# Optimization experiments

Measured on AMD Instinct MI355X. Metric: run time of the kernel, lower is better.

The kernel has to match this reference:

```python
import jax, jax.numpy as jnp
from jax import lax

D_MODEL = 1024
BATCH = 32
SEQ = 256
DEPTH = 2
DEC_BATCH = 8
DEC_SEQ = 1024
PAST_LEN = 256

GRID_W = 64
Q_BLOCK = 128
CHUNK = 128
HEAD_DIM = 64
ATTN_W = D_MODEL // 2
N_HEADS = ATTN_W // HEAD_DIM
N_KV_HEADS = N_HEADS // 4
KV_W = N_KV_HEADS * HEAD_DIM
LRU_W = D_MODEL // 4
LRU_BLOCKS = 4
LRU_BW = LRU_W // LRU_BLOCKS
CONV_W = 4
RG_C = 8.0
MLP_W = D_MODEL // 4
MLP_GROUPS = 4
MLP_GW = MLP_W // MLP_GROUPS
MIX_W = ATTN_W + LRU_W + MLP_W
IN_W = ATTN_W + 2 * KV_W + 2 * LRU_W + 2 * MLP_W
SPLITS = (ATTN_W, ATTN_W + KV_W, ATTN_W + 2 * KV_W,
          ATTN_W + 2 * KV_W + LRU_W, ATTN_W + 2 * KV_W + 2 * LRU_W)
D_FF = 4 * D_MODEL
ROPE_THETA = 10000.0
ALPHA = (2 * DEPTH) ** 0.25
BETA = (8 * DEPTH) ** -0.25
EPS = 1e-6


def _layernorm(x, g, b):
    xf = x.astype(jnp.float32)
    mu = jnp.mean(xf, -1, keepdims=True)
    var = jnp.mean(jnp.square(xf - mu), -1, keepdims=True)
    return ((xf - mu) * lax.rsqrt(var + EPS) * g + b).astype(x.dtype)


def _rmsnorm(x, g):
    xf = x.astype(jnp.float32)
    return (xf * lax.rsqrt(jnp.mean(xf * xf, -1, keepdims=True) + EPS) * g).astype(x.dtype)


def _axial_rope(x):
    L = x.shape[1]
    rows = L // GRID_W
    pos_row = jnp.repeat(jnp.arange(rows), GRID_W).astype(jnp.float32)
    pos_col = jnp.tile(jnp.arange(GRID_W), rows).astype(jnp.float32)
    n_f = HEAD_DIM // 4
    inv = ROPE_THETA ** (-jnp.arange(n_f, dtype=jnp.float32) / n_f)
    ang = jnp.concatenate([pos_row[:, None] * inv, pos_col[:, None] * inv], -1)
    cos = jnp.cos(ang)[None, :, None, :]
    sin = jnp.sin(ang)[None, :, None, :]
    x1 = x[..., 0::2].astype(jnp.float32)
    x2 = x[..., 1::2].astype(jnp.float32)
    o = jnp.stack([x1 * cos - x2 * sin, x1 * sin + x2 * cos], -1)
    return o.reshape(x.shape).astype(x.dtype)


def _block_attention(q, k, v):
    B, Lq = q.shape[:2]
    G = N_HEADS // N_KV_HEADS
    nb = Lq // Q_BLOCK
    qb = q.reshape(B, nb, Q_BLOCK, N_KV_HEADS, G, HEAD_DIM).transpose(1, 0, 2, 3, 4, 5)
    scale = HEAD_DIM ** -0.5

    def one_block(qblk):
        s = jnp.einsum('bqkgd,btkd->bkgqt', qblk, k).astype(jnp.float32) * scale
        p = jax.nn.softmax(s, axis=-1).astype(v.dtype)
        return jnp.einsum('bkgqt,btkd->bqkgd', p, v)

    o = lax.map(one_block, qb)
    return o.transpose(1, 0, 2, 3, 4, 5).reshape(B, Lq, ATTN_W)


def _dwconv(x, w, b):
    L = x.shape[1]
    left = (CONV_W - 1) // 2
    right = CONV_W - 1 - left
    xp = jnp.pad(x, ((0, 0), (left, right), (0, 0)))
    return sum(xp[:, j:j + L] * w[j] for j in range(CONV_W)) + b


def _rglru_dir(x, wa, ba, wx, bx, lam, h0):
    B, L, _ = x.shape
    xb = x.reshape(B, L, LRU_BLOCKS, LRU_BW)
    r = jax.nn.sigmoid((jnp.einsum('blnc,ncd->blnd', xb, wa).reshape(B, L, LRU_W) + ba).astype(jnp.float32))
    i = jax.nn.sigmoid((jnp.einsum('blnc,ncd->blnd', xb, wx).reshape(B, L, LRU_W) + bx).astype(jnp.float32))
    log_a = -RG_C * jax.nn.softplus(-lam.astype(jnp.float32)) * r
    a = jnp.exp(log_a)
    u = jnp.sqrt(-jnp.expm1(2.0 * log_a)) * i * x.astype(jnp.float32)

    def combine(e1, e2):
        a1, b1 = e1
        a2, b2 = e2
        return a1 * a2, a2 * b1 + b2

    A, Bc = lax.associative_scan(combine, (a, u), axis=1)
    h = A * h0.astype(jnp.float32)[:, None, :] + Bc
    return h, h[:, -1]


def _rglru_bidir(x, lp, h0):
    hf, sf = _rglru_dir(x, lp['wa'][0], lp['ba'][0], lp['wx'][0], lp['bx'][0], lp['lam'][0], h0[:, 0])
    hb, sb = _rglru_dir(jnp.flip(x, 1), lp['wa'][1], lp['ba'][1], lp['wx'][1], lp['bx'][1],
                        lp['lam'][1], h0[:, 1])
    y = (hf + jnp.flip(hb, 1)).astype(x.dtype)
    return y, jnp.stack([sf, sb], 1).astype(x.dtype)


def _chunk_gmlp(zm, lp):
    z = jax.nn.gelu(zm)
    u, v = z[..., :MLP_W], z[..., MLP_W:]
    v = _layernorm(v, lp['mlp_g'], lp['mlp_b'])
    B, L, _ = v.shape
    vb = v.reshape(B, L // CHUNK, CHUNK, MLP_GROUPS, MLP_GW)
    s = jnp.einsum('gpq,bnqgc->bnpgc', lp['ws'], vb) + lp['bs'].T[None, None, :, :, None]
    return u * s.reshape(B, L, MLP_W)


def _mixer(h, lp, ctx):
    B, L, _ = h.shape
    z = h @ lp['w_in']
    q, k, v, xr, gr, zm = jnp.split(z, SPLITS, axis=-1)
    q = _rmsnorm(q.reshape(B, L, N_HEADS, HEAD_DIM), lp['q_g'])
    k = _rmsnorm(k.reshape(B, L, N_KV_HEADS, HEAD_DIM), lp['k_g'])
    v = v.reshape(B, L, N_KV_HEADS, HEAD_DIM)
    if ctx is None:
        attn = _block_attention(q, k, v)
        h0 = jnp.zeros((B, 2, LRU_W), h.dtype)
    else:
        ck, cv, cs = ctx
        keys = jnp.concatenate([ck, _axial_rope(k)], axis=1)
        vals = jnp.concatenate([cv, v], axis=1)
        attn = _block_attention(_axial_rope(q), keys, vals)
        h0 = cs
    xc = _dwconv(xr, lp['conv_w'], lp['conv_b'])
    y_lru, s_fin = _rglru_bidir(xc, lp, h0)
    y_lru = y_lru * jax.nn.gelu(gr)
    y_mlp = _chunk_gmlp(zm, lp)
    out = jnp.concatenate([attn, y_lru, y_mlp], axis=-1) @ lp['w_out']
    return out, k, v, s_fin


def _layer(x, mod, lp, ctx):
    sh1, sc1, g1, sh2, sc2, g2 = jnp.split(mod, 6, axis=-1)
    out, k, v, s = _mixer(x * (1 + sc1) + sh1, lp, ctx)
    x = _layernorm(ALPHA * x + g1 * out, lp['ln1_g'], lp['ln1_b'])
    hff = x * (1 + sc2) + sh2
    f = jnp.square(jax.nn.relu(hff @ lp['w_ff1'] + lp['b_ff1'])) @ lp['w_ff2'] + lp['b_ff2']
    x = _layernorm(ALPHA * x + g2 * f, lp['ln2_g'], lp['ln2_b'])
    return x, k, v, s


def setup_inputs(seed: int = 0) -> dict:
    key = jax.random.key(seed)
    ks = jax.random.split(key, 40)
    nrm = lambda i, shape, s: jax.random.normal(ks[i], shape, jnp.float32) * s
    a8 = jax.random.uniform(ks[20], (DEPTH, 2, LRU_W), jnp.float32, 0.9, 0.999)
    sig = a8 ** (1.0 / RG_C)
    lam = jnp.log(sig) - jnp.log1p(-sig)
    return {
        "x_prompt": nrm(0, (BATCH, SEQ, D_MODEL), 1.0),
        "x_sample": nrm(1, (DEC_BATCH, DEC_SEQ, D_MODEL), 1.0),
        "c": nrm(2, (DEC_BATCH, D_MODEL), 1.0),
        "cache_k": nrm(3, (DEC_BATCH, DEPTH, PAST_LEN, N_KV_HEADS, HEAD_DIM), 1.0),
        "cache_v": nrm(4, (DEC_BATCH, DEPTH, PAST_LEN, N_KV_HEADS, HEAD_DIM), 1.0),
        "state_lru": nrm(5, (DEC_BATCH, DEPTH, 2, LRU_W), 0.5),
        "c_ctx": nrm(6, (D_MODEL,), 1.0),
        "w_ada": nrm(7, (DEPTH, D_MODEL, 6 * D_MODEL), 0.5 * D_MODEL ** -0.5),
        "b_ada": nrm(8, (DEPTH, 6 * D_MODEL), 0.02),
        "w_in": nrm(9, (DEPTH, D_MODEL, IN_W), D_MODEL ** -0.5),
        "q_norm_g": 1.0 + nrm(10, (DEPTH, HEAD_DIM), 0.02),
        "k_norm_g": 1.0 + nrm(11, (DEPTH, HEAD_DIM), 0.02),
        "conv_w": nrm(12, (DEPTH, CONV_W, LRU_W), CONV_W ** -0.5),
        "conv_b": nrm(13, (DEPTH, LRU_W), 0.02),
        "lru_wa": nrm(14, (DEPTH, 2, LRU_BLOCKS, LRU_BW, LRU_BW), LRU_BW ** -0.5),
        "lru_ba": nrm(15, (DEPTH, 2, LRU_W), 0.02),
        "lru_wx": nrm(16, (DEPTH, 2, LRU_BLOCKS, LRU_BW, LRU_BW), LRU_BW ** -0.5),
        "lru_bx": nrm(17, (DEPTH, 2, LRU_W), 0.02),
        "lru_lam": lam,
        "mlp_norm_g": 1.0 + nrm(18, (DEPTH, MLP_W), 0.02),
        "mlp_norm_b": nrm(19, (DEPTH, MLP_W), 0.02),
        "mlp_ws": nrm(21, (DEPTH, MLP_GROUPS, CHUNK, CHUNK), 0.5 * CHUNK ** -0.5),
        "mlp_bs": 1.0 + nrm(22, (DEPTH, MLP_GROUPS, CHUNK), 0.02),
        "w_out": nrm(23, (DEPTH, MIX_W, D_MODEL), BETA * MIX_W ** -0.5),
        "ln1_g": 1.0 + nrm(24, (DEPTH, D_MODEL), 0.02),
        "ln1_b": nrm(25, (DEPTH, D_MODEL), 0.02),
        "w_ff1": nrm(26, (DEPTH, D_MODEL, D_FF), D_MODEL ** -0.5),
        "b_ff1": nrm(27, (DEPTH, D_FF), 0.02),
        "w_ff2": nrm(28, (DEPTH, D_FF, D_MODEL), BETA * D_FF ** -0.5),
        "b_ff2": nrm(29, (DEPTH, D_MODEL), 0.02),
        "ln2_g": 1.0 + nrm(30, (DEPTH, D_MODEL), 0.02),
        "ln2_b": nrm(31, (DEPTH, D_MODEL), 0.02),
    }


def reference(x_prompt, x_sample, c, cache_k, cache_v, state_lru, c_ctx, w_ada, b_ada, w_in,
              q_norm_g, k_norm_g, conv_w, conv_b, lru_wa, lru_ba, lru_wx, lru_bx, lru_lam,
              mlp_norm_g, mlp_norm_b, mlp_ws, mlp_bs, w_out, ln1_g, ln1_b, w_ff1, b_ff1,
              w_ff2, b_ff2, ln2_g, ln2_b):
    y_prompt = x_prompt
    y_sample = x_sample
    new_k, new_v, new_s = [], [], []
    for l in range(DEPTH):
        lp = dict(w_in=w_in[l], q_g=q_norm_g[l], k_g=k_norm_g[l], conv_w=conv_w[l], conv_b=conv_b[l],
                  wa=lru_wa[l], ba=lru_ba[l], wx=lru_wx[l], bx=lru_bx[l], lam=lru_lam[l],
                  mlp_g=mlp_norm_g[l], mlp_b=mlp_norm_b[l], ws=mlp_ws[l], bs=mlp_bs[l],
                  w_out=w_out[l], ln1_g=ln1_g[l], ln1_b=ln1_b[l], w_ff1=w_ff1[l], b_ff1=b_ff1[l],
                  w_ff2=w_ff2[l], b_ff2=b_ff2[l], ln2_g=ln2_g[l], ln2_b=ln2_b[l])
        mod_ctx = (jax.nn.silu(c_ctx) @ w_ada[l] + b_ada[l])[None, None, :]
        mod_lat = (jax.nn.silu(c) @ w_ada[l] + b_ada[l])[:, None, :]
        y_prompt, k_l, v_l, s_l = _layer(y_prompt, mod_ctx, lp, None)
        new_k.append(k_l)
        new_v.append(v_l)
        new_s.append(s_l)
        y_sample, _, _, _ = _layer(y_sample, mod_lat, lp,
                                   (cache_k[:, l], cache_v[:, l], state_lru[:, l]))
    new_cache_k = jnp.stack(new_k, axis=1)
    new_cache_v = jnp.stack(new_v, axis=1)
    new_state_lru = jnp.stack(new_s, axis=1)
    return (y_prompt, y_sample, new_cache_k, new_cache_v, new_state_lru)
```

## Files before the change

### kernel.hip

```cpp
#include <hip/hip_runtime.h>
#include <hip/hip_cooperative_groups.h>
#include <cstdio>
#include <cstdint>
namespace cg = cooperative_groups;

#ifndef MULTI_LAUNCH
#define MULTI_LAUNCH 0
#endif

typedef unsigned short bf16_t;
using bf16x8 = __attribute__((ext_vector_type(8))) short;
using f32x4 = __attribute__((ext_vector_type(4))) float;
#define DEV __device__ __forceinline__
#define VTID ((int)(threadIdx.x & 255))
#define VBID ((int)(blockIdx.x * 2 + (threadIdx.x >> 8)))
#define VNB ((int)(gridDim.x * 2))

constexpr int MT = 16384;
constexpr int NPHASE = 18;
constexpr size_t OFF_YK = 16777216, OFF_YV = OFF_YK + 2097152, OFF_ST = OFF_YV + 2097152;
constexpr float ALPHA = 1.41421356237f;
constexpr float QSCALE = 0.125f * 1.4426950408889634f;
constexpr int SMEM_BYTES = 131072;

struct Params {
  const float *x_prompt, *x_sample, *c, *cache_k, *cache_v, *state_lru, *c_ctx, *w_ada, *b_ada, *w_in,
      *q_g, *k_g, *conv_w, *conv_b, *lru_wa, *lru_ba, *lru_wx, *lru_bx, *lru_lam, *mlp_g, *mlp_b, *mlp_ws, *mlp_bs,
      *w_out, *ln1_g, *ln1_b, *w_ff1, *b_ff1, *w_ff2, *b_ff2, *ln2_g, *ln2_b;
  float* out;
  bf16_t *wt_in, *wt_out, *wt_ff1, *wt_ff2, *wt_lru;
  float *mod, *rope, *cdec;
  bf16_t *abuf;
  bf16_t *zf;
  float *au;
  bf16_t *kb_lat, *vt_lat;
  bf16_t *kb_ctx, *vt_ctx;
  unsigned *bar;
  float *rstat;
};

union U8 { uint4 u; bf16x8 v; bf16_t h[8]; unsigned w[4]; };

DEV float bf2f(bf16_t h) { return __uint_as_float(((unsigned)h) << 16); }
DEV bf16_t f2bf(float f) { unsigned u = __float_as_uint(f); u += 0x7fffu + ((u >> 16) & 1u); return (bf16_t)(u >> 16); }
DEV unsigned pack2(float a, float b) { unsigned r; asm volatile("v_cvt_pk_bf16_f32 %0, %1, %2" : "=v"(r) : "v"(a), "v"(b)); return r; }
DEV float gelu_t(float x) { float y = 0.7978845608028654f * (x + 0.044715f * x * x * x); float t = 1.f - 2.f * __builtin_amdgcn_rcpf(1.f + __expf(2.f * y)); return 0.5f * x * (1.f + t); }
DEV float sigmoidf_(float x) { return __builtin_amdgcn_rcpf(1.f + __expf(-x)); }
DEV int cond_of(int m) { return m < 8192 ? 0 : 1 + ((m - 8192) >> 10); }
DEV f32x4 mfma16(bf16x8 a, bf16x8 b, f32x4 c) { return __builtin_amdgcn_mfma_f32_16x16x32_bf16(a, b, c, 0, 0, 0); }
DEV float wave_sum(float v) {
#pragma unroll
  for (int o = 32; o >= 1; o >>= 1) v += __shfl_xor(v, o);
  return v;
}

DEV void transpose_tile(const float* __restrict__ src, bf16_t* __restrict__ dst, int lds_, int ldd, char* smem) {
  float* T = (float*)smem;
  const int tid = VTID;
#pragma unroll
  for (int i = 0; i < 4; ++i) {
    int k = (tid >> 4) + 16 * i, n4 = (tid & 15) * 4;
    float4 v = *(const float4*)(src + (size_t)k * lds_ + n4);
    T[k * 65 + n4 + 0] = v.x; T[k * 65 + n4 + 1] = v.y; T[k * 65 + n4 + 2] = v.z; T[k * 65 + n4 + 3] = v.w;
  }
  __syncthreads();
#pragma unroll
  for (int i = 0; i < 2; ++i) {
    int n = (tid >> 3) + 32 * i, k8 = (tid & 7) * 8;
    U8 o;
#pragma unroll
    for (int j = 0; j < 4; ++j) o.w[j] = pack2(T[(k8 + 2 * j) * 65 + n], T[(k8 + 2 * j + 1) * 65 + n]);
    *(uint4*)(dst + (size_t)n * ldd + k8) = o.u;
  }
  __syncthreads();
}
DEV void transpose_w(const float* __restrict__ W, bf16_t* __restrict__ Wt, int K, int N, int tk, int tn, char* smem) {
  transpose_tile(W + (size_t)(tk * 64) * N + tn * 64, Wt + (size_t)(tn * 64) * K + tk * 64, N, K, smem);
}

DEV void tr_desc(const Params& p, int t, const float*& src, int& lds_, bf16_t*& dst, int& ldd) {
  if (t < 2 * 2768) {
    const int l = t / 2768, r = t % 2768;
    const float* W; bf16_t* Wt; int K, N, tk, tn;
    if (r < 448) { W = p.w_in + (size_t)l * 1024 * 1792; Wt = p.wt_in + (size_t)l * 1792 * 1024; K = 1024; N = 1792; tk = r / 28; tn = r % 28; }
    else if (r < 704) { const int i = r - 448; W = p.w_out + (size_t)l * 1024 * 1024; Wt = p.wt_out + (size_t)l * 1024 * 1024; K = 1024; N = 1024; tk = i / 16; tn = i % 16; }
    else if (r < 1728) { const int i = r - 704; W = p.w_ff1 + (size_t)l * 1024 * 4096; Wt = p.wt_ff1 + (size_t)l * 4096 * 1024; K = 1024; N = 4096; tk = i / 64; tn = i % 64; }
    else if (r < 2752) { const int i = r - 1728; W = p.w_ff2 + (size_t)l * 4096 * 1024; Wt = p.wt_ff2 + (size_t)l * 1024 * 4096; K = 4096; N = 1024; tk = i / 16; tn = i % 16; }
    else {
      const int idx = r - 2752, dir = idx >> 3, blk = (idx >> 1) & 3, mat = idx & 1;
      src = (mat == 0 ? p.lru_wa : p.lru_wx) + (size_t)(((l * 2 + dir) * 4 + blk)) * 4096; lds_ = 64;
      dst = p.wt_lru + (size_t)((((l * 2 + dir) * 4 + blk) * 2 + mat)) * 4096; ldd = 64; return;
    }
    src = W + (size_t)(tk * 64) * N + tn * 64; lds_ = N; dst = Wt + (size_t)(tn * 64) * K + tk * 64; ldd = K;
  } else {
    const int j = t - 2 * 2768, tt = j & 3, kvh = (j >> 2) & 1, l = (j >> 3) & 1, b = j >> 4;
    src = p.cache_v + ((size_t)(b * 2 + l) * 256 + tt * 64) * 128 + kvh * 64; lds_ = 128;
    dst = p.vt_lat + ((size_t)((l * 8 + b) * 2 + kvh) * 64) * 1280 + tt * 64; ldd = 1280;
  }
}

DEV void transpose_all(const Params& p, char* smem) {
  constexpr int NTR = 2 * 2768 + 128;
  float* T = (float*)smem;
  const int tid = VTID, kr = tid >> 4, n4 = (tid & 15) * 4;
  int t = VBID;
  if (t >= NTR) return;
  const float* src; bf16_t* dst; int lds_, ldd;
  tr_desc(p, t, src, lds_, dst, ldd);
  float4 cur[4];
#pragma unroll
  for (int i = 0; i < 4; ++i) cur[i] = *(const float4*)(src + (size_t)(kr + 16 * i) * lds_ + n4);
  while (t < NTR) {
    const int tn = t + VNB;
    const float* nsrc = src; bf16_t* ndst = dst; int nlds = lds_, nldd = ldd;
    float4 nxt[4];
    if (tn < NTR) {
      tr_desc(p, tn, nsrc, nlds, ndst, nldd);
#pragma unroll
      for (int i = 0; i < 4; ++i) nxt[i] = *(const float4*)(nsrc + (size_t)(kr + 16 * i) * nlds + n4);
    }
#pragma unroll
    for (int i = 0; i < 4; ++i) {
      const int k = kr + 16 * i;
      T[k * 65 + n4 + 0] = cur[i].x; T[k * 65 + n4 + 1] = cur[i].y; T[k * 65 + n4 + 2] = cur[i].z; T[k * 65 + n4 + 3] = cur[i].w;
    }
    __syncthreads();
#pragma unroll
    for (int i = 0; i < 2; ++i) {
      const int n = (tid >> 3) + 32 * i, k8 = (tid & 7) * 8;
      U8 o;
#pragma unroll
      for (int j = 0; j < 4; ++j) o.w[j] = pack2(T[(k8 + 2 * j) * 65 + n], T[(k8 + 2 * j + 1) * 65 + n]);
      *(uint4*)(dst + (size_t)n * ldd + k8) = o.u;
    }
    __syncthreads();
    if (tn < NTR) {
#pragma unroll
      for (int i = 0; i < 4; ++i) cur[i] = nxt[i];
    }
    src = nsrc; dst = ndst; lds_ = nlds; ldd = nldd; t = tn;
  }
}

DEV void phase0(const Params& p, char* smem) {
  const int tid = VTID;
  const int NT0 = 192 - 128, NITEMS = 192 + 64 + 2;
  for (int it = VBID; it < NITEMS; it += VNB) {
    if (it < 192) {
      const int l = it / 96, n0 = (it % 96) * 64;
      float* s = (float*)smem;
      float* red = s + 9 * 1024;
      for (int idx = tid; idx < 9 * 1024; idx += 256) {
        int c = idx >> 10, k = idx & 1023;
        float v = (c == 0) ? p.c_ctx[k] : p.c[(c - 1) * 1024 + k];
        s[idx] = v / (1.f + __expf(-v));
      }
      __syncthreads();
      const int w = tid >> 6, lane = tid & 63, cq = lane & 15, ks = lane >> 4;
      const int kbase = (w * 4 + ks) * 64;
      float acc[9][4];
#pragma unroll
      for (int c = 0; c < 9; ++c) { acc[c][0] = 0.f; acc[c][1] = 0.f; acc[c][2] = 0.f; acc[c][3] = 0.f; }
      const float* wp = p.w_ada + ((size_t)l * 1024 + kbase) * 6144 + n0 + cq * 4;
      for (int kb = 0; kb < 64; kb += 16) {
        float4 wv[16];
#pragma unroll
        for (int j = 0; j < 16; ++j) wv[j] = *(const float4*)(wp + (size_t)(kb + j) * 6144);
#pragma unroll
        for (int j = 0; j < 16; ++j)
#pragma unroll
          for (int c = 0; c < 9; ++c) {
            const float sv = s[c * 1024 + kbase + kb + j];
            acc[c][0] += sv * wv[j].x; acc[c][1] += sv * wv[j].y; acc[c][2] += sv * wv[j].z; acc[c][3] += sv * wv[j].w;
          }
      }
#pragma unroll
      for (int c = 0; c < 9; ++c)
#pragma unroll
        for (int e = 0; e < 4; ++e) {
          float a = acc[c][e];
          a += __shfl_xor(a, 16); a += __shfl_xor(a, 32);
          if (ks == 0) red[(w * 9 + c) * 64 + cq * 4 + e] = a;
        }
      __syncthreads();
      for (int idx = tid; idx < 576; idx += 256) {
        int c = idx >> 6, nn = idx & 63;
        float v = red[(0 * 9 + c) * 64 + nn] + red[(1 * 9 + c) * 64 + nn] + red[(2 * 9 + c) * 64 + nn] + red[(3 * 9 + c) * 64 + nn] +
                  p.b_ada[l * 6144 + n0 + nn];
        p.mod[((size_t)l * 9 + c) * 6144 + n0 + nn] = v;
      }
      __syncthreads();
    } else if (it >= NT0 + 128 && it < NT0 + 192) {
      const int j = it - NT0 - 128;
#pragma unroll
      for (int i = 0; i < 4; ++i) {
        const int e = (j * 1024 + i * 256 + tid) * 8;
        const int d = e & 63, kvh = (e >> 6) & 1, t = (e >> 7) & 255, l = (e >> 15) & 1, b = e >> 16;
        const float4 a0 = *(const float4*)(p.cache_k + e), a1 = *(const float4*)(p.cache_k + e + 4);
        U8 o; o.w[0] = pack2(a0.x, a0.y); o.w[1] = pack2(a0.z, a0.w); o.w[2] = pack2(a1.x, a1.y); o.w[3] = pack2(a1.z, a1.w);
        *(uint4*)(p.kb_lat + ((size_t)((l * 8 + b) * 2 + kvh) * 1280 + t) * 64 + d) = o.u;
      }
    } else if (it >= NT0 + 192) {
      if (it == NT0 + 192)
      for (int idx = tid; idx < 1024; idx += 256) {
        int pp = idx >> 4, f = idx & 15;
        float inv = powf(10000.f, -(float)f / 16.f);
        float ang = (float)pp * inv;
        float nrev = rintf(ang * 0.15915494309189535f);
        float r = fmaf(-nrev, 6.28125f, ang);
        r = fmaf(-nrev, 0.0019353071795864769f, r);
        p.rope[idx * 2 + 0] = __cosf(r);
        p.rope[idx * 2 + 1] = __sinf(r);
      }
      if (it == NT0 + 192)
      for (int idx = tid; idx < 1024; idx += 256) {
        const float xn = -p.lru_lam[idx];
        p.cdec[idx] = -8.f * (fmaxf(xn, 0.f) + log1pf(expf(-fabsf(xn))));
      }
    }
  }
  transpose_all(p, smem);
}

DEV void ln_mod_phase(const Params& p, int l, int mode) {
  const int lane = threadIdx.x & 63, w = threadIdx.x >> 6;
  const float* lg = nullptr; const float* lb = nullptr;
  if (mode == 1) { lg = p.ln2_g + (l - 1) * 1024; lb = p.ln2_b + (l - 1) * 1024; }
  else if (mode == 2) { lg = p.ln1_g + l * 1024; lb = p.ln1_b + l * 1024; }
  else if (mode == 3) { lg = p.ln2_g + l * 1024; lb = p.ln2_b + l * 1024; }
  const int shoff = (mode == 2) ? 3072 : 0;
  const int mstride = gridDim.x * 8;
  float4 nv[4];
  {
    const int m = blockIdx.x * 8 + w;
    const float* src = (mode == 0) ? ((m < 8192) ? p.x_prompt + (size_t)m * 1024 : p.x_sample + (size_t)(m - 8192) * 1024) : p.out + (size_t)m * 1024;
#pragma unroll
    for (int i = 0; i < 4; ++i) nv[i] = *(const float4*)(src + i * 256 + lane * 4);
  }
  for (int m = blockIdx.x * 8 + w; m < MT; m += mstride) {
    float4 v[4];
#pragma unroll
    for (int i = 0; i < 4; ++i) v[i] = nv[i];
    {
      const int mn = (m + mstride < MT) ? m + mstride : m;
      const float* src = (mode == 0) ? ((mn < 8192) ? p.x_prompt + (size_t)mn * 1024 : p.x_sample + (size_t)(mn - 8192) * 1024) : p.out + (size_t)mn * 1024;
#pragma unroll
      for (int i = 0; i < 4; ++i) nv[i] = *(const float4*)(src + i * 256 + lane * 4);
    }
    if (mode != 0) {
      float s = 0.f;
#pragma unroll
      for (int i = 0; i < 4; ++i) s += v[i].x + v[i].y + v[i].z + v[i].w;
      const float mean = wave_sum(s) * (1.f / 1024.f);
      float s2 = 0.f;
#pragma unroll
      for (int i = 0; i < 4; ++i) { float a = v[i].x - mean, b = v[i].y - mean, c = v[i].z - mean, d = v[i].w - mean; s2 += a * a + b * b + c * c + d * d; }
      const float rstd = rsqrtf(wave_sum(s2) * (1.f / 1024.f) + 1e-6f);
#pragma unroll
      for (int i = 0; i < 4; ++i) {
        float4 g = *(const float4*)(lg + i * 256 + lane * 4), b = *(const float4*)(lb + i * 256 + lane * 4);
        v[i].x = (v[i].x - mean) * rstd * g.x + b.x; v[i].y = (v[i].y - mean) * rstd * g.y + b.y;
        v[i].z = (v[i].z - mean) * rstd * g.z + b.z; v[i].w = (v[i].w - mean) * rstd * g.w + b.w;
        if (mode == 3) *(float4*)(p.out + (size_t)m * 1024 + i * 256 + lane * 4) = v[i];
      }
      if (mode != 3 && lane == 0) *(float2*)(p.rstat + (size_t)m * 2) = make_float2(mean, rstd);
    }
    if (mode != 3) {
      const float* md = p.mod + ((size_t)l * 9 + cond_of(m)) * 6144 + shoff;
#pragma unroll
      for (int i = 0; i < 4; ++i) {
        float4 sh = *(const float4*)(md + i * 256 + lane * 4), sc = *(const float4*)(md + 1024 + i * 256 + lane * 4);
        uint2 o;
        o.x = pack2(v[i].x * (1.f + sc.x) + sh.x, v[i].y * (1.f + sc.y) + sh.y);
        o.y = pack2(v[i].z * (1.f + sc.z) + sh.z, v[i].w * (1.f + sc.w) + sh.w);
        *(uint2*)(p.abuf + (size_t)m * 1024 + i * 256 + lane * 4) = o;
      }
    }
  }
}

#define LAS3 __attribute__((address_space(3)))
namespace g8 {
constexpr int BM = 256, BK = 64, HALF = 128, HTB = HALF * BK * 2, NXCD = 8, WGM = 4;
DEV int lds_byte(int r, int c) { const int st = (r >> 4) * 2 + (c >> 5), rr = r & 15, cc = c & 31, ob = rr * 64 + cc * 2; return st * 1024 + (ob ^ (((ob >> 9) & 1) << 5)); }
DEV void stage_rc(int b, int& R, int& C) { const int st = b / 1024, sb = b % 1024, swz = sb ^ (((sb >> 9) & 1) << 5); R = (st >> 1) * 16 + swz / 64; C = (st & 1) * 32 + (swz % 64) / 2; }
DEV bool unit_of(int i, int nM, int nN, int& pm, int& pn) {
  const int nwg = nM * nN;
  const long L = (long)i * gridDim.x + blockIdx.x; if (L >= nwg) return false;
  int wgid = (int)L; { const int q = nwg / NXCD, r = nwg % NXCD, xcd = wgid % NXCD, off = wgid / NXCD; wgid = (xcd < r ? xcd * (q + 1) : r * (q + 1) + (xcd - r) * q) + off; }
  const int nig = WGM * nN, gid = wgid / nig, fm = gid * WGM, gsz = (nM - fm) < WGM ? (nM - fm) : WGM;
  pm = fm + ((wgid % nig) % gsz); pn = (wgid % nig) / gsz; return true;
}
}

template <int EPI>
DEV void gemm_epilogue(const Params& p, int l, f32x4 (&acc)[2][2][4][2], int pm, int pn, int wr, int wc, int fr, int fq) {
  const int brow = pm * 256, bcol = pn * 256;
  const float* md = p.mod + ((size_t)l * 9 + cond_of(brow)) * 6144;
#pragma unroll
  for (int bj = 0; bj < 2; ++bj)
#pragma unroll
    for (int n = 0; n < 2; ++n) {
      const int col = bcol + bj * 128 + wc * 32 + n * 16 + fq * 4;
      float4 gate = make_float4(0.f, 0.f, 0.f, 0.f), bias = make_float4(0.f, 0.f, 0.f, 0.f);
      if (EPI == 2) gate = *(const float4*)(md + 2048 + col);
      if (EPI == 3) bias = *(const float4*)(p.b_ff1 + l * 4096 + col);
      if (EPI == 4) { gate = *(const float4*)(md + 5120 + col); bias = *(const float4*)(p.b_ff2 + l * 1024 + col); }
#pragma unroll
      for (int ai = 0; ai < 2; ++ai)
#pragma unroll
        for (int m = 0; m < 4; ++m) {
          const int row = brow + ai * 128 + wr * 64 + m * 16 + fr;
          const f32x4 v = acc[ai][bj][m][n];
          if (EPI == 1) {
            uint2 o; o.x = pack2(v[0], v[1]); o.y = pack2(v[2], v[3]);
            *(uint2*)(p.zf + (size_t)row * 1792 + col) = o;
          } else if (EPI == 2) {
            const float* xs = (l == 0) ? ((row < 8192) ? p.x_prompt + (size_t)row * 1024 : p.x_sample + (size_t)(row - 8192) * 1024) : p.out + (size_t)row * 1024;
            const float4 x = *(const float4*)(xs + col);
            *(float4*)(p.out + (size_t)row * 1024 + col) = make_float4(ALPHA * x.x + gate.x * v[0], ALPHA * x.y + gate.y * v[1], ALPHA * x.z + gate.z * v[2], ALPHA * x.w + gate.w * v[3]);
          } else if (EPI == 3) {
            const float t0 = fmaxf(v[0] + bias.x, 0.f), t1 = fmaxf(v[1] + bias.y, 0.f), t2 = fmaxf(v[2] + bias.z, 0.f), t3 = fmaxf(v[3] + bias.w, 0.f);
            uint2 o; o.x = pack2(t0 * t0, t1 * t1); o.y = pack2(t2 * t2, t3 * t3);
            *(uint2*)(p.zf + (size_t)row * 4096 + col) = o;
          } else {
            float* xo = p.out + (size_t)row * 1024 + col;
            const float4 x = *(const float4*)xo;
            *(float4*)xo = make_float4(ALPHA * x.x + gate.x * (v[0] + bias.x), ALPHA * x.y + gate.y * (v[1] + bias.y), ALPHA * x.z + gate.z * (v[2] + bias.z), ALPHA * x.w + gate.w * (v[3] + bias.w));
          }
        }
    }
}

template <int EPI>
DEV void gemm_epilogue_lnres(const Params& p, int l, f32x4 (&acc)[2][2][4][2], int pm, int pn, int wr, int wc, int fr, int fq) {
  const int brow = pm * 256, bcol = pn * 256;
  const float* md = p.mod + ((size_t)l * 9 + cond_of(brow)) * 6144;
  float mean[2][4], rstd[2][4];
  {
    const unsigned so = (unsigned)(brow + wr * 64 + fr) * 2u;
#pragma unroll
    for (int ai = 0; ai < 2; ++ai)
#pragma unroll
      for (int m = 0; m < 4; ++m) { const float2 t = *(const float2*)(p.rstat + (so + (unsigned)((ai * 128 + m * 16) * 2))); mean[ai][m] = t.x; rstd[ai][m] = t.y; }
  }
  const float* lg = (EPI == 2) ? p.ln2_g + (l - 1) * 1024 : p.ln1_g + l * 1024;
  const float* lb = (EPI == 2) ? p.ln2_b + (l - 1) * 1024 : p.ln1_b + l * 1024;
  const unsigned co = (unsigned)(bcol + wc * 32 + fq * 4);
  const unsigned ro = (unsigned)(brow + wr * 64 + fr) * 1024u + co;
#pragma unroll
  for (int bj = 0; bj < 2; ++bj)
#pragma unroll
    for (int n = 0; n < 2; ++n) {
      unsigned col = co + (unsigned)(bj * 128 + n * 16), rb = ro + (unsigned)(bj * 128 + n * 16);
      asm volatile("" : "+v"(col), "+v"(rb));
      float4 gate, bias = make_float4(0.f, 0.f, 0.f, 0.f);
      if (EPI == 2) gate = *(const float4*)(md + 2048 + col);
      else { gate = *(const float4*)(md + 5120 + col); bias = *(const float4*)(p.b_ff2 + l * 1024 + col); }
      const float4 g4 = *(const float4*)(lg + col), b4 = *(const float4*)(lb + col);
#pragma unroll
      for (int ai = 0; ai < 2; ++ai)
#pragma unroll
        for (int m = 0; m < 4; ++m) {
          float* xo = p.out + (rb + (unsigned)((ai * 128 + m * 16) * 1024));
          const float4 x = *(const float4*)xo;
          const float mu = mean[ai][m], rr = rstd[ai][m];
          const f32x4 v = acc[ai][bj][m][n];
          const float x0 = (x.x - mu) * rr * g4.x + b4.x, x1 = (x.y - mu) * rr * g4.y + b4.y, x2 = (x.z - mu) * rr * g4.z + b4.z, x3 = (x.w - mu) * rr * g4.w + b4.w;
          *(float4*)xo = make_float4(ALPHA * x0 + gate.x * (v[0] + bias.x), ALPHA * x1 + gate.y * (v[1] + bias.y), ALPHA * x2 + gate.z * (v[2] + bias.z), ALPHA * x3 + gate.w * (v[3] + bias.w));
        }
    }
}

template <int EPI>
DEV void gemm_phase(const Params& p, int l, const bf16_t* Ag, const bf16_t* Btg, int N, int K, LAS3 unsigned char* lds) {
  using namespace g8;
  const int tid = threadIdx.x, wid = __builtin_amdgcn_readfirstlane(tid >> 6), lane = tid & 63, wr = wid >> 2, wc = wid & 3, fr = lane & 15, fq = lane >> 4;
  const int nt = K / BK, nM = MT / BM, nN = N / BM;
  unsigned voff[2];
#pragma unroll
  for (int i = 0; i < 2; ++i) { int R, C; stage_rc(tid * 16 + i * 8192, R, C); voff[i] = (unsigned)(R * K + C) * 2u; }
  const size_t kstep = (size_t)(BK * 2);
  const size_t hstep = (size_t)HALF * K * 2;
  const size_t tstep = 2 * hstep;
  const unsigned ldsw = (unsigned)wid * 1024u;
  const int aoff = lds_byte(wr * 64 + fr, fq * 8), boff = lds_byte(wc * 32 + fr, fq * 8);
#define PG8_SA(b, h) (((b) * 2 + (h)) * HTB)
#define PG8_SB(b, h) ((4 + (b) * 2 + (h)) * HTB)
#define PG8_STAGE(bufoff, gbase) do { _Pragma("unroll") for (int _i = 0; _i < 2; ++_i) \
    __builtin_amdgcn_global_load_lds((const unsigned*)((const char*)(gbase) + voff[_i]), (LAS3 unsigned*)(lds + (bufoff) + ldsw + _i * 8192), 16, 0, 0); } while (0)
#define PG8_LDA(dst, b, h) do { _Pragma("unroll") for (int m = 0; m < 4; ++m) _Pragma("unroll") for (int k = 0; k < 2; ++k) dst[m][k] = *(const LAS3 bf16x8*)(lds + PG8_SA(b, h) + aoff + m * 2048 + k * 1024); } while (0)
#define PG8_LDB(dst, b, h) do { _Pragma("unroll") for (int n = 0; n < 2; ++n) _Pragma("unroll") for (int k = 0; k < 2; ++k) dst[n][k] = *(const LAS3 bf16x8*)(lds + PG8_SB(b, h) + boff + n * 2048 + k * 1024); } while (0)
#define PG8_MMA(ai, bj, At_, Bt_) do { __builtin_amdgcn_s_setprio(1); _Pragma("unroll") for (int m = 0; m < 4; ++m) _Pragma("unroll") for (int n = 0; n < 2; ++n) _Pragma("unroll") for (int k = 0; k < 2; ++k) \
    acc[ai][bj][m][n] = __builtin_amdgcn_mfma_f32_16x16x32_bf16(Bt_[n][k], At_[m][k], acc[ai][bj][m][n], 0, 0, 0); __builtin_amdgcn_s_setprio(0); } while (0)
#define PG8_WAIT_V(n) asm volatile("s_waitcnt vmcnt(" #n ")" ::: "memory")
#define PG8_WAIT_L(n) asm volatile("s_waitcnt lgkmcnt(" #n ")" ::: "memory")
#define PG8_BAR __builtin_amdgcn_s_barrier()
// ... 393 lines not shown
    __syncthreads();
  }
#undef ATT_LOAD
#undef ATT_STORE
  float* mrg = (float*)(sm + 73728) + (size_t)(qg * 64 + lane) * 37;
  float lt[2];
#pragma unroll
  for (int t = 0; t < 2; ++t) { float a = lrow[t]; a += __shfl_xor(a, 16); a += __shfl_xor(a, 32); lt[t] = a; }
  if (kh == 1) {
#pragma unroll
    for (int t = 0; t < 2; ++t) {
      mrg[t * 18 + 0] = mrow[t]; mrg[t * 18 + 1] = lt[t];
#pragma unroll
      for (int jn = 0; jn < 4; ++jn)
#pragma unroll
        for (int r = 0; r < 4; ++r) mrg[t * 18 + 2 + jn * 4 + r] = o[t][jn][r];
    }
  }
  __syncthreads();
  if (kh == 0) {
#pragma unroll
    for (int t = 0; t < 2; ++t) {
      const float m1 = mrg[t * 18 + 0], l1 = mrg[t * 18 + 1];
      const float mm = fmaxf(mrow[t], m1);
      const float a0 = __builtin_amdgcn_exp2f(mrow[t] - mm), a1 = __builtin_amdgcn_exp2f(m1 - mm);
      const float inv = 1.f / (a0 * lt[t] + a1 * l1);
      const float c0 = a0 * inv, c1 = a1 * inv;
      bf16_t* orow = p.abuf + (size_t)(mq + t * 16 + c15) * 1024 + h * 64 + q * 4;
#pragma unroll
      for (int jn = 0; jn < 4; ++jn) {
        const float x0 = c0 * o[t][jn][0] + c1 * mrg[t * 18 + 2 + jn * 4 + 0], x1 = c0 * o[t][jn][1] + c1 * mrg[t * 18 + 2 + jn * 4 + 1];
        const float x2 = c0 * o[t][jn][2] + c1 * mrg[t * 18 + 2 + jn * 4 + 2], x3 = c0 * o[t][jn][3] + c1 * mrg[t * 18 + 2 + jn * 4 + 3];
        uint2 ov; ov.x = pack2(x0, x1); ov.y = pack2(x2, x3);
        *(uint2*)(orow + jn * 16) = ov;
      }
    }
  }
  __syncthreads();
}

DEV void gmlp_item(const Params& p, int l, int it, char* smem) {
  const int tid = VTID, lane = tid & 63, w = tid >> 6, q = lane >> 4, c15 = lane & 15;
  const int chunk = it >> 2, g = it & 3, m0 = chunk * 128;
  bf16_t* vt = (bf16_t*)smem;
  const float* wsg = p.mlp_ws + (size_t)(l * 4 + g) * 16384;
  float4 wa[2][4][2];
#pragma unroll
  for (int nt = 0; nt < 2; ++nt)
#pragma unroll
    for (int s = 0; s < 4; ++s) {
      const float* ap = wsg + ((2 * w + nt) * 16 + c15) * 128 + s * 32 + q * 8;
      wa[nt][s][0] = *(const float4*)ap; wa[nt][s][1] = *(const float4*)(ap + 4);
    }
  uint4 vin[4];
#pragma unroll
  for (int i = 0; i < 4; ++i) { const int id = tid + 256 * i; vin[i] = *(const uint4*)(p.zf + (size_t)(m0 + (id >> 3)) * 1792 + 1536 + g * 64 + (id & 7) * 8); }
#pragma unroll
  for (int i = 0; i < 4; ++i) {
    const int id = tid + 256 * i, qq = id >> 3, cc = id & 7;
    U8 v; v.u = vin[i];
#pragma unroll
    for (int j = 0; j < 8; ++j) vt[(cc * 8 + j) * 136 + qq] = v.h[j];
  }
  __syncthreads();
  f32x4 acc[4][2];
#pragma unroll
  for (int mt = 0; mt < 4; ++mt)
#pragma unroll
    for (int nt = 0; nt < 2; ++nt) acc[mt][nt] = f32x4{0.f, 0.f, 0.f, 0.f};
#pragma unroll
  for (int s = 0; s < 4; ++s) {
    bf16x8 af[4];
#pragma unroll
    for (int mt = 0; mt < 4; ++mt) af[mt] = *(const bf16x8*)(vt + (mt * 16 + c15) * 136 + s * 32 + q * 8);
#pragma unroll
    for (int nt = 0; nt < 2; ++nt) {
      U8 bb;
      bb.w[0] = pack2(wa[nt][s][0].x, wa[nt][s][0].y); bb.w[1] = pack2(wa[nt][s][0].z, wa[nt][s][0].w);
      bb.w[2] = pack2(wa[nt][s][1].x, wa[nt][s][1].y); bb.w[3] = pack2(wa[nt][s][1].z, wa[nt][s][1].w);
#pragma unroll
      for (int mt = 0; mt < 4; ++mt) acc[mt][nt] = mfma16(af[mt], bb.v, acc[mt][nt]);
    }
  }
#pragma unroll
  for (int nt = 0; nt < 2; ++nt) {
    const int pp = (2 * w + nt) * 16 + c15;
    const size_t m = m0 + pp;
    const float bsv = p.mlp_bs[(l * 4 + g) * 128 + pp];
#pragma unroll
    for (int mt = 0; mt < 4; ++mt) {
      const int c = mt * 16 + q * 4;
      const uint2 uu = *(const uint2*)(p.zf + m * 1792 + 1280 + g * 64 + c);
      const float u0 = gelu_t(__uint_as_float(uu.x << 16)), u1 = gelu_t(__uint_as_float(uu.x & 0xffff0000u)), u2 = gelu_t(__uint_as_float(uu.y << 16)), u3 = gelu_t(__uint_as_float(uu.y & 0xffff0000u));
      uint2 o; o.x = pack2(u0 * (acc[mt][nt][0] + bsv), u1 * (acc[mt][nt][1] + bsv)); o.y = pack2(u2 * (acc[mt][nt][2] + bsv), u3 * (acc[mt][nt][3] + bsv));
      *(uint2*)(p.abuf + m * 1024 + 768 + g * 64 + c) = o;
    }
  }
  __syncthreads();
}

DEV void lru_apply_item(const Params& p, int l, int ti2) {
  const int C = VTID;
  const int ti = ti2 >> 1, th = (ti2 & 1) * 32;
  const int m0 = ti * 64;
  int ms, L, b; bool lat = m0 >= 8192;
  if (!lat) { ms = m0 & ~255; L = 256; b = m0 >> 8; } else { ms = 8192 + ((m0 - 8192) & ~1023); L = 1024; b = (m0 - 8192) >> 10; }
  const int k = (m0 - ms) >> 6, nt = L >> 6;
  const float* PCf = p.au; const float* HLf = p.au + (size_t)MT * 256;
  const float* PCb = p.au + (size_t)2 * MT * 256; const float* HLb = p.au + (size_t)3 * MT * 256;
  float cf = lat ? p.state_lru[((size_t)(b * 2 + l) * 2 + 0) * 256 + C] : 0.f;
  float cb = lat ? p.state_lru[((size_t)(b * 2 + l) * 2 + 1) * 256 + C] : 0.f;
  {
    float pc[15], hl[15];
#pragma unroll
    for (int i = 0; i < 15; ++i) {
      const bool act = i < k;
      const size_t e = (size_t)(ms + 64 * i + 63) * 256 + C;
      pc[i] = act ? PCf[e] : 1.f; hl[i] = act ? HLf[e] : 0.f;
    }
#pragma unroll
    for (int i = 0; i < 15; ++i) cf = pc[i] * cf + hl[i];
  }
  {
    float pc[15], hl[15];
#pragma unroll
    for (int i = 0; i < 15; ++i) {
      const int tix = nt - 1 - i;
      const bool act = tix > k;
      const size_t e = (size_t)(ms + 64 * tix) * 256 + C;
      pc[i] = act ? PCb[e] : 1.f; hl[i] = act ? HLb[e] : 0.f;
    }
#pragma unroll
    for (int i = 0; i < 15; ++i) cb = pc[i] * cb + hl[i];
  }
  float hf_last = 0.f, hb_first = 0.f;
#pragma unroll 16
  for (int t = th; t < th + 32; ++t) {
    const size_t m = m0 + t;
    const float hf = PCf[m * 256 + C] * cf + HLf[m * 256 + C];
    const float hb = PCb[m * 256 + C] * cb + HLb[m * 256 + C];
    const float g = gelu_t(bf2f(p.zf[m * 1792 + 1024 + C]));
    p.abuf[m * 1024 + 512 + C] = f2bf((hf + hb) * g);
    if (t == 0) hb_first = hb;
    if (t == 63) hf_last = hf;
  }
  if (!lat) {
    if (k == nt - 1 && th == 32) p.out[OFF_ST + ((size_t)(b * 2 + l) * 2 + 0) * 256 + C] = hf_last;
    if (k == 0 && th == 0) p.out[OFF_ST + ((size_t)(b * 2 + l) * 2 + 1) * 256 + C] = hb_first;
  }
}

DEV void mixer_phase(const Params& p, int l, char* smem_raw, char* smem) {
  for (int it = blockIdx.x; it < 1024; it += gridDim.x) attn_item(p, l, it, smem_raw);
  const int NITEMS = 512 + 512;
  for (int it = VBID; it < NITEMS; it += VNB) {
    if (it < 512) lru_apply_item(p, l, it);
    else gmlp_item(p, l, it - 512, smem);
  }
}

DEV void prep_phase_full(const Params& p, int l, char* smem) {
  for (int it = VBID; it < 1024; it += VNB) lru_gate_item(p, l, it, smem);
  const int lane = threadIdx.x & 63, mstride = gridDim.x * 8;
  int m = blockIdx.x * 8 + (threadIdx.x >> 6);
  const int coff = lane < 32 ? 512 + lane * 8 : 1536 + (lane - 32) * 8;
  uint4 n1 = *(const uint4*)(p.zf + (size_t)m * 1792 + coff);
  uint4 n2 = *(const uint4*)(p.zf + (size_t)((m + mstride < MT) ? m + mstride : m) * 1792 + coff);
  for (; m < MT; m += mstride) {
    const uint4 c = n1; n1 = n2;
    const int mn = (m + 2 * mstride < MT) ? m + 2 * mstride : m;
    n2 = *(const uint4*)(p.zf + (size_t)mn * 1792 + coff);
    prep_token_row(p, l, m, lane, c);
  }
}


#define XB_TMO      128
#define XB_XCNT(j)  (256  + 64 * (j))
#define XB_XSUB(j)  (1280 + 64 * (j))
#define XB_XGEN(j)  (2304 + 64 * (j))
#define XB_TOP      3328
#define XB_TOPGEN   3392
#define XCD_BAR_WORDS 3456
#define XB_SPIN_CAP (1u << 18)
#define LAS __attribute__((address_space(3)))
DEV unsigned xb_ld(unsigned* p) { return __hip_atomic_load(p, __ATOMIC_RELAXED, __HIP_MEMORY_SCOPE_AGENT); }
DEV unsigned xb_add(unsigned* p, unsigned v) { return __hip_atomic_fetch_add(p, v, __ATOMIC_RELAXED, __HIP_MEMORY_SCOPE_AGENT); }
DEV unsigned xb_xcc_id() { return (unsigned)__builtin_amdgcn_s_getreg((3 << 11) | 20) & 0xFu; }
#define XB_SPIN(cond, bar) do { unsigned _sp = 0; while (cond) { __builtin_amdgcn_s_sleep(1); \
    if ((++_sp & 255u) == 0u) { if (xb_ld(&(bar)[XB_TMO])) break; if (_sp > XB_SPIN_CAP) { atomicAdd(&(bar)[XB_TMO], 1u); break; } } } } while (0)
struct XcdBarrier { unsigned* bar; unsigned x; volatile LAS unsigned* st; };
DEV XcdBarrier xcd_barrier_post(unsigned* bar, volatile LAS unsigned* st) {
  XcdBarrier b; b.bar = bar; b.x = xb_xcc_id(); b.st = st;
  if (threadIdx.x == 0) (void)xb_add(&bar[XB_XCNT(b.x)], 1u);
  return b;
}
DEV void xcd_barrier_complete(unsigned* bar, unsigned x, unsigned& nloc, unsigned& nx) {
  const unsigned G = gridDim.x * gridDim.y * gridDim.z;
  unsigned sum, cnt, mine, sp = 0u;
  for (;;) {
    sum = 0u; cnt = 0u; mine = 0u;
#pragma unroll
    for (unsigned j = 0; j < 16; ++j) { const unsigned c = xb_ld(&bar[XB_XCNT(j)]); sum += c; cnt += (c > 0u) ? 1u : 0u; mine = (j == x) ? c : mine; }
    if (sum == G) break;
    __builtin_amdgcn_s_sleep(1);
    if ((++sp & 255u) == 0u) { if (xb_ld(&bar[XB_TMO])) break; if (sp > XB_SPIN_CAP) { atomicAdd(&bar[XB_TMO], 1u); break; } }
  }
  nloc = mine > 0u ? mine : 1u; nx = cnt > 0u ? cnt : 1u;
}
DEV void xcd_barrier(const XcdBarrier& b) {
  asm volatile("s_waitcnt vmcnt(0)" ::: "memory");
  __syncthreads();
  if (threadIdx.x == 0) {
    unsigned* bar = b.bar;
    __builtin_amdgcn_s_waitcnt(0);
    unsigned nloc = b.st[0], nx = b.st[1];
    if (nloc == 0u) { xcd_barrier_complete(bar, b.x, nloc, nx); b.st[0] = nloc; b.st[1] = nx; }
    const unsigned old = xb_add(&bar[XB_XSUB(b.x)], 1u);
    const unsigned gen = old / nloc;
    if (old + 1u == (gen + 1u) * nloc) {
      __builtin_amdgcn_fence(__ATOMIC_RELEASE, "agent");
      asm volatile("s_waitcnt vmcnt(0)" ::: "memory");
      const unsigned og = xb_add(&bar[XB_TOP], 1u);
      const unsigned tg = og / nx;
      if (og + 1u == (tg + 1u) * nx) xb_add(&bar[XB_TOPGEN], 1u);
      else XB_SPIN(xb_ld(&bar[XB_TOPGEN]) == tg, bar);
      __builtin_amdgcn_fence(__ATOMIC_ACQUIRE, "agent");
      xb_add(&bar[XB_XGEN(b.x)], 1u);
      asm volatile("s_waitcnt vmcnt(0)" ::: "memory");
    } else {
      XB_SPIN(xb_ld(&bar[XB_XGEN(b.x)]) == gen, bar);
      __builtin_amdgcn_fence(__ATOMIC_ACQUIRE, "agent");
      asm volatile("s_waitcnt vmcnt(0)" ::: "memory");
    }
  }
  __syncthreads();
}

#define PH(i, call) if (ph_lo <= (i) && (i) < ph_hi) { if ((i) > ph_lo) xcd_barrier(xb); call; }
#define LAYER(l, b) \
  PH(b + 0, ln_mod_phase(p, l, l == 0 ? 0 : 1)) \
  PH(b + 1, gemm_phase<1>(p, l, p.abuf, p.wt_in + (size_t)l * 1792 * 1024, 1792, 1024, (LAS3 unsigned char*)smem_raw)) \
  PH(b + 2, prep_phase_full(p, l, smem)) \
  PH(b + 3, mixer_phase(p, l, smem_raw, smem)) \
  PH(b + 4, gemm_phase<2>(p, l, p.abuf, p.wt_out + (size_t)l * 1024 * 1024, 1024, 1024, (LAS3 unsigned char*)smem_raw)) \
  PH(b + 5, ln_mod_phase(p, l, 2)) \
  PH(b + 6, gemm_phase<3>(p, l, p.abuf, p.wt_ff1 + (size_t)l * 4096 * 1024, 4096, 1024, (LAS3 unsigned char*)smem_raw)) \
  PH(b + 7, gemm_phase<4>(p, l, p.zf, p.wt_ff2 + (size_t)l * 1024 * 4096, 1024, 4096, (LAS3 unsigned char*)smem_raw))

__global__ void __launch_bounds__(512, 2) mega_kernel(Params p, int ph_lo, int ph_hi) {
  extern __shared__ __attribute__((aligned(16))) char smem_raw[];
  char* smem = smem_raw + (threadIdx.x >> 8) * 65536;
  __shared__ uint4 xb_words;
  if (threadIdx.x == 0) xb_words = make_uint4(0u, 0u, 0u, 0u);
  __syncthreads();
  XcdBarrier xb = xcd_barrier_post(p.bar, (volatile LAS unsigned*)&xb_words);
  if (ph_hi > 1000) { cg::grid_group grid = cg::this_grid(); grid.sync(); }
  PH(0, phase0(p, smem))
  LAYER(0, 1)
  LAYER(1, 9)
  PH(17, ln_mod_phase(p, 1, 3))
}

extern "C" void kernel_launch(void* const* d_in, const int* in_sizes, int n_in, void* d_out, int out_size, void* d_ws, size_t ws_size,
                              hipStream_t stream) {
  static int grid_blocks = 0;
  if (!grid_blocks) {
    int dev = 0, cus = 0, per_cu = 0;
    hipGetDevice(&dev);
    hipDeviceGetAttribute(&cus, hipDeviceAttributeMultiprocessorCount, dev);
    hipFuncSetAttribute((const void*)mega_kernel, hipFuncAttributeMaxDynamicSharedMemorySize, SMEM_BYTES);
    hipOccupancyMaxActiveBlocksPerMultiprocessor(&per_cu, (const void*)mega_kernel, 512, SMEM_BYTES);
    if (per_cu < 1) per_cu = 1;
    if (per_cu > 1) per_cu = 1;
    grid_blocks = cus * per_cu;
  }
  Params p{};
  const float** pin = (const float**)&p;
  for (int i = 0; i < 32; ++i) pin[i] = (const float*)d_in[i];
  p.out = (float*)d_out;
  char* ws = (char*)d_ws;
  size_t off = 0;
  p.bar = (unsigned*)(ws + off); off += 16384;
  p.rstat = (float*)(ws + off); off += (size_t)MT * 2 * 4;
  p.kb_lat = (bf16_t*)(ws + off); off += (size_t)2 * 8 * 2 * 1280 * 64 * 2;
  p.vt_lat = (bf16_t*)(ws + off); off += (size_t)2 * 8 * 2 * 1280 * 64 * 2;
  p.kb_ctx = (bf16_t*)(ws + off); off += (size_t)32 * 2 * 256 * 64 * 2;
  p.vt_ctx = (bf16_t*)(ws + off); off += (size_t)32 * 2 * 256 * 64 * 2;
  p.wt_in = (bf16_t*)(ws + off); off += (size_t)2 * 1792 * 1024 * 2;
  p.wt_out = (bf16_t*)(ws + off); off += (size_t)2 * 1024 * 1024 * 2;
  p.wt_ff1 = (bf16_t*)(ws + off); off += (size_t)2 * 4096 * 1024 * 2;
  p.wt_ff2 = (bf16_t*)(ws + off); off += (size_t)2 * 4096 * 1024 * 2;
  p.wt_lru = (bf16_t*)(ws + off); off += (size_t)64 * 4096 * 2;
  p.mod = (float*)(ws + off); off += (size_t)2 * 9 * 6144 * 4;
  p.rope = (float*)(ws + off); off += (size_t)2048 * 4;
  p.cdec = (float*)(ws + off); off += (size_t)1024 * 4;
  p.abuf = (bf16_t*)(ws + off); off += (size_t)MT * 1024 * 2;
  p.zf = (bf16_t*)(ws + off);
  p.au = (float*)(ws + off + (size_t)MT * 1792 * 2);
  off += (size_t)MT * 4096 * 2;
  if (off > ws_size) { fprintf(stderr, "workspace too small: need %zu have %zu\n", off, ws_size); return; }
  (void)hipMemsetAsync(p.bar, 0, XCD_BAR_WORDS * 4, stream);
#if MULTI_LAUNCH
  for (int ph = 0; ph < NPHASE; ++ph) {
    hipLaunchKernelGGL(mega_kernel, dim3(grid_blocks), dim3(512), SMEM_BYTES, stream, p, ph, ph + 1);
  }
#else
  int lo = 0, hi = NPHASE;
  void* args[] = {&p, &lo, &hi};
  hipError_t e = hipLaunchCooperativeKernel((void*)mega_kernel, dim3(grid_blocks), dim3(512), args, SMEM_BYTES, stream);
  if (e != hipSuccess) fprintf(stderr, "cooperative launch failed: %s (grid %d)\n", hipGetErrorString(e), grid_blocks);
#endif
}
```

Before: 1.366 ms.

## Remap token rows and LRU/gMLP items so each XCD works on a contiguous slice

Adds an xrow permutation so the LN/modulation and prep phases assign token rows to blocks such that each XCD (blockIdx & 7) handles a contiguous 2048-row range. The mixer and LRU-gate phases also get a fixed item-to-block mapping keyed on XCD, so producer and consumer phases touch the same rows on the same XCD. The aim is better L2 locality across phases on the chiplet GPU. The fixed mapping assumes the grid is exactly 256 blocks with two virtual blocks each, and drops the strided loops that made the code work for other grid sizes.

```diff
diff --git a/kernel.hip b/kernel.hip
--- a/kernel.hip
+++ b/kernel.hip
@@ -46,6 +46,7 @@
 DEV unsigned pack2(float a, float b) { unsigned r; asm volatile("v_cvt_pk_bf16_f32 %0, %1, %2" : "=v"(r) : "v"(a), "v"(b)); return r; }
 DEV float gelu_t(float x) { float y = 0.7978845608028654f * (x + 0.044715f * x * x * x); float t = 1.f - 2.f * __builtin_amdgcn_rcpf(1.f + __expf(2.f * y)); return 0.5f * x * (1.f + t); }
 DEV float sigmoidf_(float x) { return __builtin_amdgcn_rcpf(1.f + __expf(-x)); }
+DEV int xrow(int vm) { const int k = vm >> 11, c = (vm & 2047) >> 3, w = vm & 7; return ((c & 7) << 11) + (k << 8) + ((c >> 3) << 3) + w; }
 DEV int cond_of(int m) { return m < 8192 ? 0 : 1 + ((m - 8192) >> 10); }
 DEV f32x4 mfma16(bf16x8 a, bf16x8 b, f32x4 c) { return __builtin_amdgcn_mfma_f32_16x16x32_bf16(a, b, c, 0, 0, 0); }
 DEV float wave_sum(float v) {
@@ -232,17 +233,18 @@
   const int mstride = gridDim.x * 8;
   float4 nv[4];
   {
-    const int m = blockIdx.x * 8 + w;
+    const int m = xrow(blockIdx.x * 8 + w);
     const float* src = (mode == 0) ? ((m < 8192) ? p.x_prompt + (size_t)m * 1024 : p.x_sample + (size_t)(m - 8192) * 1024) : p.out + (size_t)m * 1024;
 #pragma unroll
     for (int i = 0; i < 4; ++i) nv[i] = *(const float4*)(src + i * 256 + lane * 4);
   }
-  for (int m = blockIdx.x * 8 + w; m < MT; m += mstride) {
+  for (int vm = blockIdx.x * 8 + w; vm < MT; vm += mstride) {
+    const int m = xrow(vm);
     float4 v[4];
 #pragma unroll
     for (int i = 0; i < 4; ++i) v[i] = nv[i];
     {
-      const int mn = (m + mstride < MT) ? m + mstride : m;
+      const int mn = xrow((vm + mstride < MT) ? vm + mstride : vm);
       const float* src = (mode == 0) ? ((mn < 8192) ? p.x_prompt + (size_t)mn * 1024 : p.x_sample + (size_t)(mn - 8192) * 1024) : p.out + (size_t)mn * 1024;
 #pragma unroll
       for (int i = 0; i < 4; ++i) nv[i] = *(const float4*)(src + i * 256 + lane * 4);
@@ -942,25 +944,29 @@
 
 DEV void mixer_phase(const Params& p, int l, char* smem_raw, char* smem) {
   for (int it = blockIdx.x; it < 1024; it += gridDim.x) attn_item(p, l, it, smem_raw);
-  const int NITEMS = 512 + 512;
-  for (int it = VBID; it < NITEMS; it += VNB) {
-    if (it < 512) lru_apply_item(p, l, it);
-    else gmlp_item(p, l, it - 512, smem);
+  {
+    const int it = 64 * (blockIdx.x & 7) + (blockIdx.x >> 3) * 2 + (threadIdx.x >> 8);
+    lru_apply_item(p, l, it);
+    gmlp_item(p, l, it, smem);
   }
 }
 
 DEV void prep_phase_full(const Params& p, int l, char* smem) {
-  for (int it = VBID; it < 1024; it += VNB) lru_gate_item(p, l, it, smem);
+  {
+    const int xcd = blockIdx.x & 7, lh = (blockIdx.x >> 3) * 2 + (threadIdx.x >> 8);
+#pragma unroll 1
+    for (int k = 0; k < 2; ++k) { const int li = lh + 64 * k; lru_gate_item(p, l, (32 * xcd + (li >> 2)) * 4 + (li & 3), smem); }
+  }
   const int lane = threadIdx.x & 63, mstride = gridDim.x * 8;
-  int m = blockIdx.x * 8 + (threadIdx.x >> 6);
+  int vm = blockIdx.x * 8 + (threadIdx.x >> 6);
   const int coff = lane < 32 ? 512 + lane * 8 : 1536 + (lane - 32) * 8;
-  uint4 n1 = *(const uint4*)(p.zf + (size_t)m * 1792 + coff);
-  uint4 n2 = *(const uint4*)(p.zf + (size_t)((m + mstride < MT) ? m + mstride : m) * 1792 + coff);
-  for (; m < MT; m += mstride) {
+  uint4 n1 = *(const uint4*)(p.zf + (size_t)xrow(vm) * 1792 + coff);
+  uint4 n2 = *(const uint4*)(p.zf + (size_t)xrow((vm + mstride < MT) ? vm + mstride : vm) * 1792 + coff);
+  for (; vm < MT; vm += mstride) {
     const uint4 c = n1; n1 = n2;
-    const int mn = (m + 2 * mstride < MT) ? m + 2 * mstride : m;
+    const int mn = xrow((vm + 2 * mstride < MT) ? vm + 2 * mstride : vm);
     n2 = *(const uint4*)(p.zf + (size_t)mn * 1792 + coff);
-    prep_token_row(p, l, m, lane, c);
+    prep_token_row(p, l, xrow(vm), lane, c);
   }
 }
 
```

Result: no change. 1.345 ms (-1.6%).
